# Kernel tuning notes

Hardware: AMD Instinct MI355X
Metric: run time of the kernel (lower is better)

The kernel has to match this reference:

```python
"""Hybrid bidirectional encoder trunk: parallel head groups (Fourier token mixing + multi-head latent attention) + SwiGLU FFN.

Inputs:  x_prompt (BATCH, SEQ, D_MODEL), x_sample (DEC_BATCH, DEC_SEQ, D_MODEL), per-layer weights stacked on a leading DEPTH axis.
Outputs: (y_prompt (BATCH, SEQ, D_MODEL), y_sample (DEC_BATCH, DEC_SEQ, D_MODEL)), same weights for both request groups.
"""
import math
import jax, jax.numpy as jnp
from jax import lax

D_MODEL = 1024
BATCH = 4
SEQ = 8192
DEPTH = 1
DEC_BATCH = 32
DEC_SEQ = 2048

N_FGROUPS = 4
FGROUP_DIM = 64
F_WIDTH = N_FGROUPS * FGROUP_DIM
N_HEADS = 6
QK_NOPE_DIM = 128
QK_ROPE_DIM = 64
V_HEAD_DIM = 128
QK_HEAD_DIM = QK_NOPE_DIM + QK_ROPE_DIM
Q_LORA_RANK = 384
KV_LORA_RANK = 256
ATTN_WIDTH = N_HEADS * V_HEAD_DIM
MIX_WIDTH = F_WIDTH + ATTN_WIDTH
IN_WIDTH = F_WIDTH + Q_LORA_RANK + KV_LORA_RANK + QK_ROPE_DIM
D_FF = ((8 * D_MODEL // 3 + 255) // 256) * 256
ROPE_THETA = 10000.0
EPS = 1e-6
Q_BLOCK = 128
SM_SCALE = 1.0 / math.sqrt(QK_HEAD_DIM)


def rms_norm(x, g):
    xf = x.astype(jnp.float32)
    y = xf * lax.rsqrt(jnp.mean(xf * xf, axis=-1, keepdims=True) + EPS)
    return (y * g.astype(jnp.float32)).astype(x.dtype)


def rope_tables(seq_len):
    inv_freq = 1.0 / (ROPE_THETA ** (jnp.arange(0, QK_ROPE_DIM, 2, dtype=jnp.float32) / QK_ROPE_DIM))
    ang = jnp.arange(seq_len, dtype=jnp.float32)[:, None] * inv_freq[None, :]
    return jnp.cos(ang), jnp.sin(ang)


def apply_rope(x, cos, sin):
    xf = x.astype(jnp.float32)
    x1, x2 = jnp.split(xf, 2, axis=-1)
    return jnp.concatenate([x1 * cos - x2 * sin, x2 * cos + x1 * sin], axis=-1).astype(x.dtype)


def fourier_mix(u):
    b, s, _ = u.shape
    ug = u.reshape(b, s, N_FGROUPS, FGROUP_DIM).astype(jnp.float32)
    f = jnp.fft.fft2(ug, axes=(1, 3), norm="ortho").real
    return f.reshape(b, s, F_WIDTH).astype(u.dtype)


def latent_attention(q_nope, q_rope, k_nope, k_rope, v):
    b, s, h, _ = q_nope.shape
    nb = s // Q_BLOCK
    qn = q_nope.reshape(b, nb, Q_BLOCK, h, QK_NOPE_DIM).swapaxes(0, 1)
    qr = q_rope.reshape(b, nb, Q_BLOCK, h, QK_ROPE_DIM).swapaxes(0, 1)

    def block(args):
        qn_b, qr_b = args
        sc = (jnp.einsum('bqhd,bkhd->bhqk', qn_b, k_nope, preferred_element_type=jnp.float32)
              + jnp.einsum('bqhr,bkr->bhqk', qr_b, k_rope, preferred_element_type=jnp.float32)) * SM_SCALE
        p = jax.nn.softmax(sc, axis=-1)
        return jnp.einsum('bhqk,bkhd->bqhd', p.astype(v.dtype), v)

    o = lax.map(block, (qn, qr))
    return o.swapaxes(0, 1).reshape(b, s, h * V_HEAD_DIM)


def token_mixer(xn, w_in, q_norm_g, w_q_up, kv_norm_g, w_kv_up, w_out):
    b, s, _ = xn.shape
    hcat = xn @ w_in
    o1 = F_WIDTH
    o2 = o1 + Q_LORA_RANK
    o3 = o2 + KV_LORA_RANK
    u_f = hcat[..., :o1]
    c_q = hcat[..., o1:o2]
    c_kv = hcat[..., o2:o3]
    k_rope_raw = hcat[..., o3:]
    y_f = fourier_mix(u_f)
    cos, sin = rope_tables(s)
    q = (rms_norm(c_q, q_norm_g) @ w_q_up).reshape(b, s, N_HEADS, QK_HEAD_DIM)
    q_nope = q[..., :QK_NOPE_DIM]
    q_rope = apply_rope(q[..., QK_NOPE_DIM:], cos[:, None, :], sin[:, None, :])
    kv = (rms_norm(c_kv, kv_norm_g) @ w_kv_up).reshape(b, s, N_HEADS, QK_NOPE_DIM + V_HEAD_DIM)
    k_nope = kv[..., :QK_NOPE_DIM]
    v = kv[..., QK_NOPE_DIM:]
    k_rope = apply_rope(k_rope_raw, cos, sin)
    y_a = latent_attention(q_nope, q_rope, k_nope, k_rope, v)
    return jnp.concatenate([y_f, y_a], axis=-1) @ w_out


def swiglu(xn, w_gate, w_up, w_down):
    return (jax.nn.silu(xn @ w_gate) * (xn @ w_up)) @ w_down


def setup_inputs(seed: int = 0) -> dict:
    key = jax.random.key(seed)
    ks = jax.random.split(key, 16)
    f32 = jnp.float32

    def w(k, shape, fan_in):
        return jax.random.normal(k, shape, f32) * (fan_in ** -0.5)

    def gain(k, shape):
        return 1.0 + 0.02 * jax.random.normal(k, shape, f32)

    return {
        "x_prompt": jax.random.normal(ks[0], (BATCH, SEQ, D_MODEL), f32),
        "x_sample": jax.random.normal(ks[1], (DEC_BATCH, DEC_SEQ, D_MODEL), f32),
        "norm_mix_g": gain(ks[2], (DEPTH, D_MODEL)),
        "w_in": w(ks[3], (DEPTH, D_MODEL, IN_WIDTH), D_MODEL),
        "q_norm_g": gain(ks[4], (DEPTH, Q_LORA_RANK)),
        "w_q_up": w(ks[5], (DEPTH, Q_LORA_RANK, N_HEADS * QK_HEAD_DIM), Q_LORA_RANK),
        "kv_norm_g": gain(ks[6], (DEPTH, KV_LORA_RANK)),
        "w_kv_up": w(ks[7], (DEPTH, KV_LORA_RANK, N_HEADS * (QK_NOPE_DIM + V_HEAD_DIM)), KV_LORA_RANK),
        "w_out": w(ks[8], (DEPTH, MIX_WIDTH, D_MODEL), MIX_WIDTH),
        "norm_ffn_g": gain(ks[9], (DEPTH, D_MODEL)),
        "w_gate": w(ks[10], (DEPTH, D_MODEL, D_FF), D_MODEL),
        "w_up": w(ks[11], (DEPTH, D_MODEL, D_FF), D_MODEL),
        "w_down": w(ks[12], (DEPTH, D_FF, D_MODEL), D_FF),
        "final_norm_g": gain(ks[13], (D_MODEL,)),
    }


def reference(x_prompt, x_sample, norm_mix_g, w_in, q_norm_g, w_q_up, kv_norm_g, w_kv_up, w_out,
              norm_ffn_g, w_gate, w_up, w_down, final_norm_g):
    def trunk(x):
        for l in range(DEPTH):
            x = x + token_mixer(rms_norm(x, norm_mix_g[l]), w_in[l], q_norm_g[l], w_q_up[l],
                                kv_norm_g[l], w_kv_up[l], w_out[l])
            x = x + swiglu(rms_norm(x, norm_ffn_g[l]), w_gate[l], w_up[l], w_down[l])
        return rms_norm(x, final_norm_g)

    y_prompt = trunk(x_prompt)
    y_sample = trunk(x_sample)
    return (y_prompt, y_sample)
```

## Files before the change

kernel.hip:

```cpp
#include <hip/hip_runtime.h>
#include <hip/hip_cooperative_groups.h>
#include <cstdio>
#include <cstdint>
namespace cg = cooperative_groups;

#define LAS __attribute__((address_space(3)))
typedef unsigned short bf16_t;
typedef short bf16x8 __attribute__((ext_vector_type(8)));
typedef short s16x4 __attribute__((ext_vector_type(4)));
typedef float f32x4 __attribute__((ext_vector_type(4)));
typedef float f32x2 __attribute__((ext_vector_type(2)));
typedef float f32x16 __attribute__((ext_vector_type(16)));
typedef unsigned u32x4 __attribute__((ext_vector_type(4)));
typedef unsigned u32x2 __attribute__((ext_vector_type(2)));

constexpr int T = 98304, TP = 32768, SP = 8192, SS = 2048, DM = 1024, DFF = 2816;
constexpr float EPS = 1e-6f;
constexpr int KP = SP / 2 + 128, KS = SS / 2 + 128;
constexpr size_t MiB = 1u << 20;
constexpr size_t OFF_WIN = 0;
constexpr size_t OFF_WQ = OFF_WIN + 1280 * 1024 * 2;
constexpr size_t OFF_WKV = OFF_WQ + 1280 * 384 * 2;
constexpr size_t OFF_WOUT = OFF_WKV + 1536 * 256 * 2;
constexpr size_t OFF_WGU = OFF_WOUT + 1024 * 1024 * 2;
// ... 217 lines not shown
#pragma unroll
      for (int r = 0; r < 4; ++r) { const float* src = xrow(p, t + r);
#pragma unroll
        for (int i = 0; i < 4; ++i) v[r][i] = *(const f32x4*)(src + i * 256 + lane * 4); }
#pragma unroll
      for (int r = 0; r < 4; ++r) { float a = 0.f;
#pragma unroll
        for (int i = 0; i < 4; ++i) a += v[r][i][0] * v[r][i][0] + v[r][i][1] * v[r][i][1] + v[r][i][2] * v[r][i][2] + v[r][i][3] * v[r][i][3];
        ss[r] = a; }
#pragma unroll
      for (int o = 32; o >= 1; o >>= 1) {
#pragma unroll
        for (int r = 0; r < 4; ++r) ss[r] += __shfl_xor(ss[r], o); }
#pragma unroll
      for (int r = 0; r < 4; ++r) { const float rs = __builtin_amdgcn_rsqf(ss[r] * (1.0f / DM) + EPS);
#pragma unroll
        for (int i = 0; i < 4; ++i) *(u32x2*)(xn + (size_t)(t + r) * DM + i * 256 + lane * 4) = pack4(v[r][i] * rs); }
    }
  }
  {
    f32x2* tab = (f32x2*)(ws + OFF_ROPE);
    for (int g = bid * 512 + tid; g < 8192 * 32; g += nb * 512) {
      const int pos = g >> 5, i = g & 31;
      double f = 0.15915494309189535;
      const double r = 0.74989420933245582;
      for (int e = 0; e < i; ++e) f *= r;
      double a = (double)pos * f; a -= __builtin_floor(a);
      const float fr = (float)a;
      tab[g] = (f32x2){__builtin_amdgcn_cosf(fr), __builtin_amdgcn_sinf(fr)};
    }
  }
  {
    LAS float* ctab = (LAS float*)lds;
    if (tid < 64) ctab[tid] = __builtin_amdgcn_cosf((float)tid * (1.0f / 64.0f));
    __syncthreads();
    bf16_t* wt = (bf16_t*)(ws + OFF_WIN);
    for (int g = bid * 512 + tid; g < 512 * 1024; g += nb * 512) {
      const int j = g >> 10, k = g & 1023, part = j >> 8, grp = (j >> 6) & 3, cp = j & 63;
      const float* src = p.w_in + (size_t)k * 960 + grp * 64; float a = 0.f;
      for (int c = 0; c < 64; c += 4) { const f32x4 w = *(const f32x4*)(src + c);
#pragma unroll
        for (int e = 0; e < 4; ++e) a += w[e] * ctab[((c + e) * cp + part * 16) & 63]; }
      wt[(size_t)j * 1024 + k] = f2bf(a * 0.125f * p.norm_mix_g[k]);
    }
    __syncthreads();
  }
  wprep(p, lds, 0, 3, bid, nb, wid_k);
}

constexpr int BK = 64, HTB = 128 * 64 * 2;
__device__ __forceinline__ int lds_byte(int r, int c) { const int st = (r >> 4) * 2 + (c >> 5), rr = r & 15, cc = c & 31, ob = rr * 64 + cc * 2; return st * 1024 + (ob ^ (((ob >> 9) & 1) << 5)); }
__device__ __forceinline__ void stage_rc(int b, int& R, int& C) { const int st = b / 1024, sb = b % 1024, swz = sb ^ (((sb >> 9) & 1) << 5); R = (st >> 1) * 16 + swz / 64; C = (st & 1) * 32 + (swz % 64) / 2; }

struct Unit { const bf16_t* A; const bf16_t* Bt; int lda, ldb, K, epi, pm, pn; };
enum { E_G1 = 0, E_DFT, E_Q, E_KV, E_OUT, E_GU, E_DOWN };

typedef f32x4 Acc[2][2][4][2];

template <int BJ0, int BJ1>
__device__ __forceinline__ void row_ssq_to_lds(const Acc& acc, LAS float* P, int wr, int wc, int fr, int fq) {
#pragma unroll
  for (int ai = 0; ai < 2; ++ai)
#pragma unroll
    for (int m = 0; m < 4; ++m) {
      float s = 0.f;
#pragma unroll
      for (int bj = BJ0; bj < BJ1; ++bj)
#pragma unroll
        for (int n = 0; n < 2; ++n) { const f32x4 x = acc[ai][bj][m][n]; s += (x[0] * x[0] + x[1] * x[1]) + (x[2] * x[2] + x[3] * x[3]); }
      { auto r16 = __builtin_amdgcn_permlane16_swap(__float_as_uint(s), __float_as_uint(s), false, false); s = __uint_as_float(r16[0]) + __uint_as_float(r16[1]); }
      { auto r32 = __builtin_amdgcn_permlane32_swap(__float_as_uint(s), __float_as_uint(s), false, false); s = __uint_as_float(r32[0]) + __uint_as_float(r32[1]); }
      if (fq == 0) P[(ai * 128 + wr * 64 + m * 16 + fr) * 4 + wc] = s;
    }
}

__device__ __forceinline__ u32x4 pack8(f32x4 a, f32x4 b) { u32x4 w; w.x = cvt_pk_bf16(a[0], a[1]); w.y = cvt_pk_bf16(a[2], a[3]); w.z = cvt_pk_bf16(b[0], b[1]); w.w = cvt_pk_bf16(b[2], b[3]); return w; }
template <int EPI>
__device__ __forceinline__ void epilogue(const Params& p, const Unit& u, Acc& acc, LAS char* lds, int tid, int wr, int wc, int fr, int fq) {
  char* ws = p.ws;
  const int brow = u.pm * 256;
  LAS float* P = (LAS float*)(lds + 8 * HTB);
  const int rl0 = wr * 64 + fr;
  const int cl0 = wc * 32 + fq * 8;
  switch (EPI) {
    case E_G1: {
      const int pn = u.pn;
      if (pn < 2) {
        const bool prm = brow < TP; const int S = prm ? SP : SS, tt = prm ? brow : brow - TP, b = tt / S, s0 = tt % S;
        bf16_t* base = (bf16_t*)(ws + (prm ? OFF_UTP : OFF_UTS)) + (size_t)(b * 256) * (2 * S) + pn * S + s0;
        const size_t ldu = 2 * S;
#pragma unroll
        for (int ai = 0; ai < 2; ++ai)
#pragma unroll
          for (int m = 0; m < 4; ++m)
#pragma unroll
            for (int bj = 0; bj < 2; ++bj) *(u32x4*)(base + (size_t)(ai * 128 + rl0 + m * 16) * ldu + bj * 128 + cl0) = pack8(acc[ai][bj][m][0], acc[ai][bj][m][1]);
      } else if (pn == 2) {
        row_ssq_to_lds<0, 2>(acc, P, wr, wc, fr, fq);
        __syncthreads();
        bf16_t* o = (bf16_t*)(ws + OFF_CKV);
#pragma unroll
        for (int ai = 0; ai < 2; ++ai)
#pragma unroll
          for (int m = 0; m < 4; ++m) {
            const int rl = ai * 128 + rl0 + m * 16; const f32x4 q = *(LAS f32x4*)(P + rl * 4);
            const float rs = __builtin_amdgcn_rsqf(((q[0] + q[1]) + (q[2] + q[3])) * (1.0f / 256.0f) + EPS);
#pragma unroll
// ... 55 lines not shown
        for (int m = 0; m < 4; ++m) {
          const int rl = ai * 128 + rl0 + m * 16; const f32x2 sq = *(const f32x2*)(ssq + (size_t)(brow + rl) * 2);
          const float rs = __builtin_amdgcn_rsqf((sq.x + sq.y) * (1.0f / 384.0f) + EPS) * QS;
#pragma unroll
          for (int bj = 0; bj < 2; ++bj) {
            const int g = u.pn * 4 + bj * 2 + (wc >> 1);
            if (g >= 18) continue;
            if (g % 3 == 2) {
              const int i0 = (wc & 1) * 16 + fq * 4; const f32x2* tp = tab + (size_t)(pos0 + rl) * 32 + i0;
              f32x4 lo, hi; const f32x4 x1 = acc[ai][bj][m][0] * rs, x2 = acc[ai][bj][m][1] * rs;
#pragma unroll
              for (int j = 0; j < 4; ++j) { const f32x2 cs = tp[j]; lo[j] = x1[j] * cs.x - x2[j] * cs.y; hi[j] = x2[j] * cs.x + x1[j] * cs.y; }
              bf16_t* q = o + (size_t)(brow + rl) * 1152 + g * 64 + i0;
              *(u32x2*)q = pack4(lo); *(u32x2*)(q + 32) = pack4(hi);
            } else {
              *(u32x4*)(o + (size_t)(brow + rl) * 1152 + u.pn * 256 + bj * 128 + cl0) = pack8(acc[ai][bj][m][0] * rs, acc[ai][bj][m][1] * rs);
            }
          }
        }
    } break;
    case E_KV: {
      bf16_t* ok = (bf16_t*)(ws + OFF_KN); bf16_t* ov = (bf16_t*)(ws + OFF_V);
#pragma unroll
      for (int ai = 0; ai < 2; ++ai)
#pragma unroll
        for (int m = 0; m < 4; ++m) {
          const size_t ro = (size_t)(brow + ai * 128 + rl0 + m * 16) * 768 + u.pn * 128 + cl0;
          *(u32x4*)(ok + ro) = pack8(acc[ai][0][m][0], acc[ai][0][m][1]); *(u32x4*)(ov + ro) = pack8(acc[ai][1][m][0], acc[ai][1][m][1]);
        }
    } break;
    case E_OUT: {
      const float* xb = xrow(p, brow); bf16_t* ob = (bf16_t*)(ws + OFF_X1B) + (size_t)brow * DM;
      f32x4 ra[2][2][2], rb[2][2][2];
#define EO_LOAD(R, B) do { _Pragma("unroll") for (int m = 0; m < 2; ++m) _Pragma("unroll") for (int bj = 0; bj < 2; ++bj) _Pragma("unroll") for (int n = 0; n < 2; ++n) \
        R[m][bj][n] = *(const f32x4*)(xb + (size_t)(((B) >> 1) * 128 + rl0 + (((B) & 1) * 2 + m) * 16) * DM + u.pn * 256 + bj * 128 + cl0 + n * 4); } while (0)
#define EO_PROC(R, B) do { _Pragma("unroll") for (int m = 0; m < 2; ++m) _Pragma("unroll") for (int bj = 0; bj < 2; ++bj) { const int ai_ = (B) >> 1, mm_ = ((B) & 1) * 2 + m; \
        const size_t off = (size_t)(ai_ * 128 + rl0 + mm_ * 16) * DM + u.pn * 256 + bj * 128 + cl0; \
        const f32x4 v0 = acc[ai_][bj][mm_][0] + R[m][bj][0], v1 = acc[ai_][bj][mm_][1] + R[m][bj][1]; acc[ai_][bj][mm_][0] = v0; acc[ai_][bj][mm_][1] = v1; \
        *(u32x4*)(ob + off) = pack8(v0, v1); } } while (0)
#define EO_FENCE() do { asm volatile("" ::: "memory"); __builtin_amdgcn_sched_barrier(0); } while (0)
      EO_LOAD(ra, 0); EO_LOAD(rb, 1); EO_FENCE();
      EO_PROC(ra, 0); EO_FENCE(); EO_LOAD(ra, 2); EO_FENCE();
      EO_PROC(rb, 1); EO_FENCE(); EO_LOAD(rb, 3); EO_FENCE();
      EO_PROC(ra, 2); EO_FENCE();
      EO_PROC(rb, 3); EO_FENCE();
#undef EO_LOAD
#undef EO_PROC
      row_ssq_to_lds<0, 2>(acc, P, wr, wc, fr, fq);
      __syncthreads();
      if (tid < 256) { const f32x4 q = *(LAS f32x4*)(P + tid * 4); ((float*)(ws + OFF_SSQ1))[(size_t)(brow + tid) * 4 + u.pn] = (q[0] + q[1]) + (q[2] + q[3]); }
    } break;
    case E_GU: {
      bf16_t* o = (bf16_t*)(ws + OFF_H);
      const float* ssq = (const float*)(ws + OFF_SSQ1);
#pragma unroll
      for (int ai = 0; ai < 2; ++ai)
#pragma unroll
        for (int m = 0; m < 4; ++m) {
          const int rl = ai * 128 + rl0 + m * 16; const f32x4 sq = *(const f32x4*)(ssq + (size_t)(brow + rl) * 4);
          const float rs = __builtin_amdgcn_rsqf(((sq[0] + sq[1]) + (sq[2] + sq[3])) * (1.0f / DM) + EPS);
          const float rsl = rs * -1.4426950408889634f; u32x4 w;
#pragma unroll
          for (int n = 0; n < 2; ++n)
#pragma unroll
            for (int jp = 0; jp < 2; ++jp) {
              const f32x2 a0 = {acc[ai][0][m][n][2 * jp], acc[ai][0][m][n][2 * jp + 1]}, a1 = {acc[ai][1][m][n][2 * jp], acc[ai][1][m][n][2 * jp + 1]};
              const f32x2 g = a0 * rs, uu = a1 * rs, e2 = a0 * rsl;
              const f32x2 d = (f32x2){__builtin_amdgcn_exp2f(e2.x), __builtin_amdgcn_exp2f(e2.y)} + 1.0f;
              const f32x2 hh = (g * uu) * (f32x2){__builtin_amdgcn_rcpf(d.x), __builtin_amdgcn_rcpf(d.y)};
              w[n * 2 + jp] = cvt_pk_bf16(hh.x, hh.y); }
          *(u32x4*)(o + (size_t)(brow + rl) * DFF + u.pn * 128 + cl0) = w;
        }
    } break;
    default: {
      float* o = p.out + (size_t)brow * DM; const bf16_t* x1b = (const bf16_t*)(ws + OFF_X1B) + (size_t)brow * DM;
      u32x4 ra[2][2], rb[2][2];
#define ED_LOAD(R, B) do { _Pragma("unroll") for (int m = 0; m < 2; ++m) _Pragma("unroll") for (int bj = 0; bj < 2; ++bj) \
        R[m][bj] = *(const u32x4*)(x1b + (size_t)(((B) >> 1) * 128 + rl0 + (((B) & 1) * 2 + m) * 16) * DM + u.pn * 256 + bj * 128 + cl0); } while (0)
#define ED_PROC(R, B) do { _Pragma("unroll") for (int m = 0; m < 2; ++m) _Pragma("unroll") for (int bj = 0; bj < 2; ++bj) { const int ai_ = (B) >> 1, mm_ = ((B) & 1) * 2 + m; const u32x4 w = R[m][bj]; \
        acc[ai_][bj][mm_][0] = acc[ai_][bj][mm_][0] + (f32x4){__uint_as_float(w.x << 16), __uint_as_float(w.x & 0xffff0000u), __uint_as_float(w.y << 16), __uint_as_float(w.y & 0xffff0000u)}; \
        acc[ai_][bj][mm_][1] = acc[ai_][bj][mm_][1] + (f32x4){__uint_as_float(w.z << 16), __uint_as_float(w.z & 0xffff0000u), __uint_as_float(w.w << 16), __uint_as_float(w.w & 0xffff0000u)}; } } while (0)
      ED_LOAD(ra, 0); ED_LOAD(rb, 1); EO_FENCE();
      ED_PROC(ra, 0); EO_FENCE(); ED_LOAD(ra, 2); EO_FENCE();
      ED_PROC(rb, 1); EO_FENCE(); ED_LOAD(rb, 3); EO_FENCE();
      ED_PROC(ra, 2); ED_PROC(rb, 3); EO_FENCE();
#undef ED_LOAD
#undef ED_PROC
      row_ssq_to_lds<0, 2>(acc, P, wr, wc, fr, fq);
      __syncthreads();
      float* ssq = (float*)(ws + OFF_SSQ2);
      unsigned* cnt = (unsigned*)(ws + OFF_CNT) + u.pm * 16;
      if (tid < 256) { const f32x4 q = *(LAS f32x4*)(P + tid * 4);
        __hip_atomic_store(ssq + (size_t)(brow + tid) * 4 + u.pn, (q[0] + q[1]) + (q[2] + q[3]), __ATOMIC_RELAXED, __HIP_MEMORY_SCOPE_AGENT);
        asm volatile("s_waitcnt vmcnt(0)" ::: "memory");
        if ((tid & 63) == 0) __hip_atomic_fetch_add(cnt, 1u, __ATOMIC_RELAXED, __HIP_MEMORY_SCOPE_AGENT); }
      if (__builtin_amdgcn_readfirstlane(tid >> 6) == 0) {
        unsigned spins = 0;
        while ((unsigned)__builtin_amdgcn_readfirstlane(__hip_atomic_load(cnt, __ATOMIC_RELAXED, __HIP_MEMORY_SCOPE_AGENT)) < 16u) { __builtin_amdgcn_s_sleep(2); if (++spins > (1u << 22)) break; }
        __builtin_amdgcn_fence(__ATOMIC_ACQUIRE, "agent");
      }
      asm volatile("s_waitcnt vmcnt(0) lgkmcnt(0)" ::: "memory");
      __syncthreads();
      asm volatile("" ::: "memory"); __builtin_amdgcn_sched_barrier(0);
      int rl0b = rl0, cl0b = cl0; asm volatile("" : "+v"(rl0b), "+v"(cl0b));
      const float* fg = p.final_g + u.pn * 256 + cl0b;
      f32x4 gv[2][2];
#pragma unroll
      for (int bj = 0; bj < 2; ++bj)
#pragma unroll
        for (int n = 0; n < 2; ++n) gv[bj][n] = *(const f32x4*)(fg + bj * 128 + n * 4);
#pragma unroll
      for (int ai = 0; ai < 2; ++ai)
#pragma unroll
// ... 7 lines not shown
          if (m & 1) { asm volatile("" ::: "memory"); __builtin_amdgcn_sched_barrier(0); }
        }
    } break;
  }
}

__device__ __forceinline__ bool reg_map(int NU, int nN, int c, int i, int& pm, int& pn, int& idx_out) {
  const int xcd = c & 7, l = c >> 3, chunk = (NU + 7) >> 3, li = i * 32 + l, idx = xcd * chunk + li;
  if (li >= chunk || idx >= NU) return false;
  const int nig = 8 * nN, gid = idx / nig, r = idx % nig;
  pm = gid * 8 + (r & 7); pn = r >> 3; idx_out = idx; return true;
}
__device__ __forceinline__ bool get_unit(const Params& p, int ph, int c, int i, Unit& u) {
  char* ws = p.ws; int pm, pn, idx;
  switch (ph) {
    case 1: if (!reg_map(384 * 5, 5, c, i, pm, pn, idx)) return false;
      u.A = (const bf16_t*)(ws + OFF_XN) + (size_t)pm * 256 * 1024; u.lda = 1024; u.Bt = (const bf16_t*)(ws + OFF_WIN) + (size_t)pn * 256 * 1024; u.ldb = 1024; u.K = 1024; u.epi = E_G1; u.pm = pm; u.pn = pn;
      if (pn < 2) { const bf16_t* t = u.A; u.A = u.Bt; u.Bt = t; }
      return true;
    case 2: {
      const int xcd = c & 7, l = c >> 3;
      if (l < 17) { if (i > 0) return false;
        const int un = xcd * 17 + l, type = un / 68, r = un % 68, b = r & 3; pm = r >> 2;
        u.A = (const bf16_t*)(ws + OFF_DFTP) + (size_t)pm * 256 * (2 * KP) + type * KP; u.lda = 2 * KP; u.Bt = (const bf16_t*)(ws + OFF_UTFP) + (size_t)b * 256 * (2 * KP) + type * KP; u.ldb = 2 * KP; u.K = KP;
        u.pn = (type * 4 + b) * 4352 + pm * 256; u.pm = 0; }
      else { const int li = (l - 17) + 15 * i; if (li >= 40) return false;
        const int su = xcd * 40 + li, type = su / 160, r = su % 160, b = r / 5; pm = r % 5;
        u.A = (const bf16_t*)(ws + OFF_DFTS) + (size_t)pm * 256 * (2 * KS) + type * KS; u.lda = 2 * KS; u.Bt = (const bf16_t*)(ws + OFF_UTFS) + (size_t)b * 256 * (2 * KS) + type * KS; u.ldb = 2 * KS; u.K = KS;
        u.pn = (type * 32 + b) * 1280 + pm * 256; u.pm = 1; }
      u.epi = E_DFT; return true; }
    case 3: {
      const int NU = 384 * 11, xcd = c & 7, l = c >> 3, chunk = NU / 8, li = i * 32 + l; idx = xcd * chunk + li;
      if (li >= chunk) return false;
      const int gid = idx / 88, r = idx % 88; pm = gid * 8 + (r & 7); pn = r >> 3;
      if (pn < 5) { u.A = (const bf16_t*)(ws + OFF_CQ) + (size_t)pm * 256 * 384; u.lda = 384; u.Bt = (const bf16_t*)(ws + OFF_WQ) + (size_t)pn * 256 * 384; u.ldb = 384; u.K = 384; u.epi = E_Q; u.pn = pn; }
      else { pn -= 5; u.A = (const bf16_t*)(ws + OFF_CKV) + (size_t)pm * 256 * 256; u.lda = 256; u.Bt = (const bf16_t*)(ws + OFF_WKV) + (size_t)pn * 256 * 256; u.ldb = 256; u.K = 256; u.epi = E_KV; u.pn = pn; }
      u.pm = pm; return true; }
    case 4: if (!reg_map(384 * 4, 4, c, i, pm, pn, idx)) return false;
      u.A = (const bf16_t*)(ws + OFF_XN) + (size_t)pm * 256 * 1024; u.lda = 1024; u.Bt = (const bf16_t*)(ws + OFF_WOUT) + (size_t)pn * 256 * 1024; u.ldb = 1024; u.K = 1024; u.epi = E_OUT; u.pm = pm; u.pn = pn; return true;
    case 5: if (!reg_map(384 * 22, 22, c, i, pm, pn, idx)) return false;
      u.A = (const bf16_t*)(ws + OFF_X1B) + (size_t)pm * 256 * 1024; u.lda = 1024; u.Bt = (const bf16_t*)(ws + OFF_WGU) + (size_t)pn * 256 * 1024; u.ldb = 1024; u.K = 1024; u.epi = E_GU; u.pm = pm; u.pn = pn; return true;
    default: if (!reg_map(384 * 4, 4, c, i, pm, pn, idx)) return false;
      u.A = (const bf16_t*)(ws + OFF_H) + (size_t)pm * 256 * DFF; u.lda = DFF; u.Bt = (const bf16_t*)(ws + OFF_WD) + (size_t)pn * 256 * DFF; u.ldb = DFF; u.K = DFF; u.epi = E_DOWN; u.pm = pm; u.pn = pn; return true;
  }
}

__device__ __forceinline__ void dft_combine(const Params& p, int wid_k) {
  const int tid = opaque_tid(wid_k);
  char* ws = p.ws; bf16_t* cat = (bf16_t*)(ws + OFF_XN);
#pragma unroll
  for (int part = 0; part < 2; ++part) {
    const int S = part ? SS : SP, NB = part ? 32 : 4, RP = part ? 1280 : 4352, H = S / 2, t0 = part ? TP : 0;
    const bf16_t* pq = (const bf16_t*)(ws + (part ? OFF_PQS : OFF_PQP));
    const int nitem = NB * (H + 1) * 32, stride = gridDim.x * 512;
    for (int g0 = blockIdx.x * 512 + tid; g0 < nitem; g0 += 4 * stride) {
      u32x4 pw[4], qw[4];
#pragma unroll
      for (int i = 0; i < 4; ++i) { const int g = g0 + i * stride < nitem ? g0 + i * stride : g0; const int c8 = (g & 31) * 8, r = g >> 5, b = r / (H + 1), k = r % (H + 1);
        pw[i] = *(const u32x4*)(pq + ((size_t)(0 * NB + b) * RP + k) * 256 + c8); qw[i] = *(const u32x4*)(pq + ((size_t)(1 * NB + b) * RP + k) * 256 + c8); }
#pragma unroll
      for (int i = 0; i < 4; ++i) { const int g = g0 + i * stride; if (g >= nitem) break;
        const int c8 = (g & 31) * 8, r = g >> 5, b = r / (H + 1), k = r % (H + 1);
        u32x4 ys, yd;
#pragma unroll
        for (int e = 0; e < 4; ++e) { const float p0 = __uint_as_float(pw[i][e] << 16), p1 = __uint_as_float(pw[i][e] & 0xffff0000u), q0 = __uint_as_float(qw[i][e] << 16), q1 = __uint_as_float(qw[i][e] & 0xffff0000u);
          ys[e] = cvt_pk_bf16(p0 + q0, p1 + q1); yd[e] = cvt_pk_bf16(p0 - q0, p1 - q1); }
        *(u32x4*)(cat + (size_t)(t0 + b * S + k) * DM + c8) = ys;
        if (k > 0 && k < H) *(u32x4*)(cat + (size_t)(t0 + b * S + S - k) * DM + c8) = yd; }
    }
  }
}

template <int PH>
__device__ __forceinline__ void gemm_phase(const Params& p, LAS char* lds, int wid_k) {
  const int tid = opaque_tid(wid_k), wid = __builtin_amdgcn_readfirstlane(tid >> 6), lane = tid & 63, wr = wid >> 2, wc = wid & 3, fr = lane & 15, fq = lane >> 4;
  Unit u, nx;
  bool have = get_unit(p, PH, blockIdx.x, 0, u);
  if (!have) return;
  unsigned voffA[2], voffB[2]; const char *gA0, *gA1, *gB0, *gB1;
#define G_SETUP(U) do { int t2_ = opaque_tid(wid_k); _Pragma("unroll") for (int i_ = 0; i_ < 2; ++i_) { int sR_, sC_; stage_rc(t2_ * 16 + i_ * 8192, sR_, sC_); \
      const int rho_ = sR_ & 31, sRb_ = (sR_ & ~31) + 8 * ((rho_ & 15) >> 2) + 4 * (rho_ >> 4) + (rho_ & 3); \
      voffA[i_] = (unsigned)(sR_ * (U).lda + sC_) * 2u; voffB[i_] = (unsigned)(sRb_ * (U).ldb + sC_) * 2u; } \
    gA0 = (const char*)(U).A; gA1 = gA0 + (size_t)128 * (U).lda * 2; gB0 = (const char*)(U).Bt; gB1 = gB0 + (size_t)128 * (U).ldb * 2; } while (0)
  const unsigned ldsw = (unsigned)wid * 1024u;
  const int aoff = lds_byte(wr * 64 + fr, fq * 8), boff = lds_byte(wc * 32 + fr, fq * 8);
#define G_SA(b, h) (((b) * 2 + (h)) * HTB)
#define G_SB(b, h) ((4 + (b) * 2 + (h)) * HTB)
#define G_STAGE(bufoff, gbase, voff, kt) do { _Pragma("unroll") for (int _i = 0; _i < 2; ++_i) \
    __builtin_amdgcn_global_load_lds((const unsigned*)((gbase) + (size_t)(kt) * (BK * 2) + (voff)[_i]), (LAS unsigned*)(lds + (bufoff) + ldsw + _i * 8192), 16, 0, 0); } while (0)
#define G_LDA(dst, b, h) do { _Pragma("unroll") for (int m = 0; m < 4; ++m) _Pragma("unroll") for (int k = 0; k < 2; ++k) dst[m][k] = *(const LAS bf16x8*)(lds + G_SA(b, h) + aoff + m * 2048 + k * 1024); } while (0)
#define G_LDB(dst, b, h) do { _Pragma("unroll") for (int n = 0; n < 2; ++n) _Pragma("unroll") for (int k = 0; k < 2; ++k) dst[n][k] = *(const LAS bf16x8*)(lds + G_SB(b, h) + boff + n * 2048 + k * 1024); } while (0)
#define G_MMA(ai, bj, At, Bt) do { __builtin_amdgcn_s_setprio(1); _Pragma("unroll") for (int m = 0; m < 4; ++m) _Pragma("unroll") for (int n = 0; n < 2; ++n) _Pragma("unroll") for (int k = 0; k < 2; ++k) \
    acc[ai][bj][m][n] = __builtin_amdgcn_mfma_f32_16x16x32_bf16(Bt[n][k], At[m][k], acc[ai][bj][m][n], 0, 0, 0); __builtin_amdgcn_s_setprio(0); } while (0)
#define WAIT_V(n) asm volatile("s_waitcnt vmcnt(" #n ")" ::: "memory")
#define WAIT_L(n) asm volatile("s_waitcnt lgkmcnt(" #n ")" ::: "memory")
#define BAR __builtin_amdgcn_s_barrier()
#define SCHED __builtin_amdgcn_sched_barrier(0)
#define G_PROLOGUE() do { G_STAGE(G_SB(0, 0), gB0, voffB, 0); G_STAGE(G_SA(0, 0), gA0, voffA, 0); G_STAGE(G_SB(0, 1), gB1, voffB, 0); G_STAGE(G_SA(0, 1), gA1, voffA, 0); \
    G_STAGE(G_SB(1, 0), gB0, voffB, 1); G_STAGE(G_SA(1, 0), gA0, voffA, 1); G_STAGE(G_SB(1, 1), gB1, voffB, 1); } while (0)
  G_SETUP(u);
  asm volatile("s_waitcnt vmcnt(0) lgkmcnt(0)" ::: "memory");
  __syncthreads();
  G_PROLOGUE();
  for (int ui = 0; have; ++ui) {
    const int nt = u.K / BK;
    G_SETUP(u);
    Acc acc;
#pragma unroll
    for (int a = 0; a < 2; ++a)
#pragma unroll
      for (int b = 0; b < 2; ++b)
#pragma unroll
        for (int m = 0; m < 4; ++m)
#pragma unroll
          for (int n = 0; n < 2; ++n) acc[a][b][m][n] = (f32x4){0.f, 0.f, 0.f, 0.f};
    bf16x8 At[4][2], B0[2][2], B1[2][2];
    asm volatile("s_waitcnt vmcnt(0) lgkmcnt(0)" ::: "memory");
    __syncthreads();
    if (wr == 1) BAR;
  for (int t = 0; t < nt - 2; t += 2) {
      G_LDB(B0, 0, 0); SCHED; G_LDA(At, 0, 0); G_STAGE(G_SA(1, 1), gA1, voffA, t + 1);
      WAIT_L(8); BAR; WAIT_L(0); G_MMA(0, 0, At, B0); BAR; SCHED;
      G_LDB(B1, 0, 1); G_STAGE(G_SB(0, 0), gB0, voffB, t + 2);
      BAR; WAIT_L(0); G_MMA(0, 1, At, B1); BAR;
      G_LDA(At, 0, 1); G_STAGE(G_SA(0, 0), gA0, voffA, t + 2);
      BAR; WAIT_L(0); G_MMA(1, 0, At, B0); BAR; SCHED;
      G_STAGE(G_SB(0, 1), gB1, voffB, t + 2);
      WAIT_V(6); BAR; G_MMA(1, 1, At, B1); BAR;
      G_LDB(B0, 1, 0); SCHED; G_LDA(At, 1, 0); G_STAGE(G_SA(0, 1), gA1, voffA, t + 2);
      WAIT_L(8); BAR; WAIT_L(0); G_MMA(0, 0, At, B0); BAR; SCHED;
      G_LDB(B1, 1, 1); G_STAGE(G_SB(1, 0), gB0, voffB, t + 3);
      BAR; WAIT_L(0); G_MMA(0, 1, At, B1); BAR;
      G_LDA(At, 1, 1); G_STAGE(G_SA(1, 0), gA0, voffA, t + 3);
      BAR; WAIT_L(0); G_MMA(1, 0, At, B0); BAR; SCHED;
      G_STAGE(G_SB(1, 1), gB1, voffB, t + 3);
      WAIT_V(6); BAR; G_MMA(1, 1, At, B1); BAR;
    }
    { G_LDB(B0, 0, 0); G_LDA(At, 0, 0); G_STAGE(G_SA(1, 1), gA1, voffA, nt - 1);
      BAR; WAIT_L(0); G_MMA(0, 0, At, B0); BAR;
      G_LDB(B1, 0, 1); BAR; WAIT_L(0); G_MMA(0, 1, At, B1); BAR;
      G_LDA(At, 0, 1); WAIT_V(4); BAR; WAIT_L(0); G_MMA(1, 0, At, B0); G_MMA(1, 1, At, B1); BAR; }
    { G_LDB(B0, 1, 0); G_LDA(At, 1, 0); WAIT_V(2); BAR; WAIT_L(0); G_MMA(0, 0, At, B0); BAR;
      G_LDB(B1, 1, 1); WAIT_V(0); BAR; WAIT_L(0); G_MMA(0, 1, At, B1); BAR;
      G_LDA(At, 1, 1); BAR; WAIT_L(0); G_MMA(1, 0, At, B0); G_MMA(1, 1, At, B1); BAR; }
    if (wr == 0) BAR;
    asm volatile("" ::: "memory"); SCHED;
    const bool hn = get_unit(p, PH, blockIdx.x, ui + 1, nx);
    if (hn) { G_SETUP(nx); G_PROLOGUE(); }
    asm volatile("" ::: "memory"); SCHED;
    { int te = opaque_tid(wid_k);
      const int ewid = te >> 6, elane = te & 63, ewr = ewid >> 2, ewc = ewid & 3, efr = elane & 15, efq = elane >> 4;
      if (PH == 1) epilogue<E_G1>(p, u, acc, lds, te, ewr, ewc, efr, efq);
      else if (PH == 2) epilogue<E_DFT>(p, u, acc, lds, te, ewr, ewc, efr, efq);
      else if (PH == 3) { if (u.epi == E_Q) epilogue<E_Q>(p, u, acc, lds, te, ewr, ewc, efr, efq); else epilogue<E_KV>(p, u, acc, lds, te, ewr, ewc, efr, efq); }
      else if (PH == 4) epilogue<E_OUT>(p, u, acc, lds, te, ewr, ewc, efr, efq);
      else if (PH == 5) epilogue<E_GU>(p, u, acc, lds, te, ewr, ewc, efr, efq);
      else epilogue<E_DOWN>(p, u, acc, lds, te, ewr, ewc, efr, efq); }
    u = nx; have = hn;
  }
  asm volatile("s_waitcnt vmcnt(0) lgkmcnt(0)" ::: "memory");
  __syncthreads();
}

constexpr int SHM_V = 64 * 128 * 2, SHM_K = 64 * 192 * 2;
#define KSWZ(row, colB) ((row) * 384 + ((colB) ^ ((((row) >> 1) & 7) << 4)))
#define SBAR() __builtin_amdgcn_sched_barrier(0)
constexpr float THR = 8.0f;
__device__ __forceinline__ int crow(int r, int hi) { return (r & 3) + 8 * (r >> 2) + 4 * hi; }
__device__ __forceinline__ void partialSM(f32x16& p0, f32x16& p1, float& m_reg, float& mn, float& alpha) {
  float pmax = p0[0];
#pragma unroll
  for (int r = 1; r < 16; ++r) pmax = fmaxf(pmax, p0[r]);
#pragma unroll
  for (int r = 0; r < 16; ++r) pmax = fmaxf(pmax, p1[r]);
  { auto rr = __builtin_amdgcn_permlane32_swap(__float_as_uint(pmax), __float_as_uint(pmax), false, false); pmax = fmaxf(__uint_as_float(rr[0]), __uint_as_float(rr[1])); }
  if (__builtin_expect(__all(pmax - m_reg <= THR), 1)) { mn = m_reg; alpha = 1.f; }
  else { mn = fmaxf(m_reg, pmax); alpha = __builtin_amdgcn_exp2f(m_reg - mn); m_reg = mn; }
#pragma unroll
  for (int r = 0; r < 16; ++r) p0[r] = p0[r] - mn;
#pragma unroll
  for (int r = 0; r < 16; ++r) p1[r] = p1[r] - mn;
#pragma unroll
  for (int r = 0; r < 16; ++r) p0[r] = __builtin_amdgcn_exp2f(p0[r]);
}
__device__ __forceinline__ void finishSM(f32x16& p0, f32x16& p1, float alpha, float& l_reg, bf16x8& pa0, bf16x8& pa1, bf16x8& pa2, bf16x8& pa3) {
#pragma unroll
  for (int r = 0; r < 16; ++r) p1[r] = __builtin_amdgcn_exp2f(p1[r]);
  float ps = 0;
#pragma unroll
  for (int r = 0; r < 16; ++r) ps += p0[r];
#pragma unroll
  for (int r = 0; r < 16; ++r) ps += p1[r];
  { auto rr = __builtin_amdgcn_permlane32_swap(__float_as_uint(ps), __float_as_uint(ps), false, false); ps = __uint_as_float(rr[0]) + __uint_as_float(rr[1]); }
  l_reg = l_reg * alpha + ps;
#define PK4(P, BASE, OUT) do { unsigned a0 = cvt_pk_bf16(P[BASE + 0], P[BASE + 1]), a1 = cvt_pk_bf16(P[BASE + 2], P[BASE + 3]);   \
    unsigned b0 = cvt_pk_bf16(P[BASE + 4], P[BASE + 5]), b1 = cvt_pk_bf16(P[BASE + 6], P[BASE + 7]);                              \
    auto r0 = __builtin_amdgcn_permlane32_swap(a0, b0, false, false); auto r1 = __builtin_amdgcn_permlane32_swap(a1, b1, false, false); \
    u32x4 w = {r0[0], r1[0], r0[1], r1[1]}; OUT = *reinterpret_cast<bf16x8*>(&w); } while (0)
  PK4(p0, 0, pa0); PK4(p0, 8, pa1); PK4(p1, 0, pa2); PK4(p1, 8, pa3);
#undef PK4
}
__device__ __forceinline__ int v_st(int k, int c) { const int kk = (k & ~0xC) | ((k & 4) << 1) | ((k & 8) >> 1); return ((kk >> 3) * 4 + (c >> 5)) * 512 + ((kk & 7) * 32 + (c & 31)) * 2; }
__device__ __forceinline__ int v_rd_base(int lane) { return ((lane & 3) << 3) | (((lane >> 2) & 3) << 6) | (((lane >> 4) & 1) << 5) | (((lane >> 5) & 1) << 8); }
constexpr int v_rd_off(int d0, int ks, int half) { return d0 * 512 + ks * 4096 + half * 2048; }
struct VF { s16x4 l0, h0, l1, h1, l2, h2, l3, h3; };
#define TRR(off) __builtin_amdgcn_ds_read_tr16_b64_v4i16((LAS s16x4*)(vb + (off)))
template <int D0> __device__ __forceinline__ void load_vf(VF& f, LAS char* vb) {
  f.l0 = TRR(v_rd_off(D0, 0, 0)); f.h0 = TRR(v_rd_off(D0, 0, 1)); f.l1 = TRR(v_rd_off(D0, 1, 0)); f.h1 = TRR(v_rd_off(D0, 1, 1));
  f.l2 = TRR(v_rd_off(D0, 2, 0)); f.h2 = TRR(v_rd_off(D0, 2, 1)); f.l3 = TRR(v_rd_off(D0, 3, 0)); f.h3 = TRR(v_rd_off(D0, 3, 1));
}
// ... 94 lines not shown
  if (grp == 0) LBAR();
  if (hi == 0) li_l[r32] = l_reg; asm volatile("s_waitcnt lgkmcnt(0)" ::: "memory");
  bf16_t* Ow = Ob + (size_t)(wid * 32) * 1024;
  float rli[16];
#pragma unroll
  for (int r = 0; r < 16; ++r) rli[r] = __builtin_amdgcn_rcpf(li_l[crow(r, hi)]);
  LAS char* ot = lds + 3 * SHM_V + 2 * SHM_K + 2048 + wid * 4096;
#pragma unroll
  for (int d0 = 0; d0 < 4; ++d0) {
#pragma unroll
    for (int r = 0; r < 16; ++r) *(LAS bf16_t*)(ot + crow(r, hi) * 80 + r32 * 2) = f2bf(o[d0][r] * rli[r]);
    asm volatile("s_waitcnt lgkmcnt(0)" ::: "memory");
    u32x4 v0 = *(LAS u32x4*)(ot + (lane >> 2) * 80 + (lane & 3) * 16), v1 = *(LAS u32x4*)(ot + (16 + (lane >> 2)) * 80 + (lane & 3) * 16);
    asm volatile("s_waitcnt lgkmcnt(0)" ::: "memory");
    *(u32x4*)(Ow + (size_t)(lane >> 2) * 1024 + d0 * 32 + (lane & 3) * 8) = v0;
    *(u32x4*)(Ow + (size_t)(16 + (lane >> 2)) * 1024 + d0 * 32 + (lane & 3) * 8) = v1;
  }
#undef SLOAD
#undef SWRITE
#undef SWAIT
#undef RESC
#undef LBAR
#undef LP
}

__device__ __forceinline__ void attn_phase(const Params& p, LAS char* lds, int wid_k) {
  char* ws = p.ws; const int c = blockIdx.x, xcd = c & 7, l = c >> 3;
  const bf16_t* Q = (const bf16_t*)(ws + OFF_Q); const bf16_t* Kn = (const bf16_t*)(ws + OFF_KN); const bf16_t* Kr = (const bf16_t*)(ws + OFF_KR); const bf16_t* V = (const bf16_t*)(ws + OFF_V);
  bf16_t* cat = (bf16_t*)(ws + OFF_XN);
  for (int i = 0; i < 9; ++i) {
    int b, h, t0, seq, tq;
    if (i < 3) { const int bh = i * 8 + xcd; b = bh / 6; h = bh % 6; seq = SP; t0 = b * SP; tq = t0 + l * 256; }
    else { const int bh = ((i - 3) * 8 + xcd) * 4 + (l >> 3); b = bh / 6; h = bh % 6; seq = SS; t0 = TP + b * SS; tq = t0 + (l & 7) * 256; }
    attn_unit(Q + (size_t)tq * 1152 + h * 192, Kn + (size_t)t0 * 768 + h * 128, Kr + (size_t)t0 * 64, V + (size_t)t0 * 768 + h * 128, cat + (size_t)tq * 1024 + 256 + h * 128, seq, lds, wid_k);
  }
}

constexpr int SHM_BYTES = 136 * 1024;

__global__ void __launch_bounds__(512) fwd_megakernel(Params p) {
  extern __shared__ __attribute__((aligned(16))) char shm_[];
  LAS char* lds = (LAS char*)shm_;
  cg::grid_group grid = cg::this_grid();
  const int wid_k = __builtin_amdgcn_readfirstlane((int)threadIdx.x >> 6);
  volatile LAS unsigned* xst = (volatile LAS unsigned*)(lds + SHM_BYTES - 16);
  if (opaque_tid(wid_k) == 0) { xst[0] = 0u; xst[1] = 0u; }
  __syncthreads();
  XcdBarrier xb = xcd_barrier_post((unsigned*)(p.ws + OFF_BAR), xst, wid_k);
  phaseA(p, lds, wid_k);
  if (p.ws == nullptr) grid.sync();
  xcd_barrier(xb, wid_k);
#ifndef NO_P1
  gemm_phase<1>(p, lds, wid_k);
  { const int l_ = blockIdx.x >> 3; if (l_ >= 16) { const int bk_ = (blockIdx.x & 7) * 16 + (l_ - 16); dft_gen(p, bk_, 128, wid_k); wprep(p, lds, 3, 4, bk_, 128, wid_k); wprep(p, lds, 5, 6, bk_, 128, wid_k); } }
#endif
  xcd_barrier(xb, wid_k);
#ifndef NO_P2
  dft_fold(p, wid_k);
  xcd_barrier(xb, wid_k);
  gemm_phase<2>(p, lds, wid_k);
  { const int l_ = blockIdx.x >> 3; if (l_ >= 17) wprep(p, lds, 4, 5, (blockIdx.x & 7) * 15 + (l_ - 17), 120, wid_k); }
#endif
  xcd_barrier(xb, wid_k);
#ifndef NO_P3
  dft_combine(p, wid_k);
  gemm_phase<3>(p, lds, wid_k);
#endif
  xcd_barrier(xb, wid_k);
#ifndef NO_ATTN
  attn_phase(p, lds, wid_k);
#endif
  xcd_barrier(xb, wid_k);
#ifndef NO_P4
  gemm_phase<4>(p, lds, wid_k);
#endif
  xcd_barrier(xb, wid_k);
#ifndef NO_P5
  gemm_phase<5>(p, lds, wid_k);
#endif
  xcd_barrier(xb, wid_k);
#ifndef NO_P6
  gemm_phase<6>(p, lds, wid_k);
#endif
}

extern "C" void kernel_launch(void* const* d_in, const int* in_sizes, int n_in, void* d_out, int out_size, void* d_ws, size_t ws_size, hipStream_t stream) {
  if (n_in != 14 || ws_size < WS_NEED || out_size != T * DM) { fprintf(stderr, "kernel_launch: unexpected shapes (n_in %d, ws %zu, out %d)\n", n_in, ws_size, out_size); return; }
  static int grid_blocks = 0;
  if (!grid_blocks) {
    hipFuncSetAttribute((const void*)fwd_megakernel, hipFuncAttributeMaxDynamicSharedMemorySize, SHM_BYTES);
    int dev = 0, cus = 0, per_cu = 0;
    hipGetDevice(&dev);
    hipDeviceGetAttribute(&cus, hipDeviceAttributeMultiprocessorCount, dev);
    hipOccupancyMaxActiveBlocksPerMultiprocessor(&per_cu, fwd_megakernel, 512, SHM_BYTES);
    if (per_cu < 1) { fprintf(stderr, "kernel_launch: occupancy 0\n"); return; }
    grid_blocks = cus < 256 ? cus : 256;
    if (grid_blocks != 256) fprintf(stderr, "kernel_launch: warning: %d CUs\n", cus);
  }
  Params p{};
  p.x_prompt = (const float*)d_in[0]; p.x_sample = (const float*)d_in[1]; p.norm_mix_g = (const float*)d_in[2]; p.w_in = (const float*)d_in[3];
  p.q_norm_g = (const float*)d_in[4]; p.w_q_up = (const float*)d_in[5]; p.kv_norm_g = (const float*)d_in[6]; p.w_kv_up = (const float*)d_in[7];
  p.w_out = (const float*)d_in[8]; p.norm_ffn_g = (const float*)d_in[9]; p.w_gate = (const float*)d_in[10]; p.w_up = (const float*)d_in[11];
  p.w_down = (const float*)d_in[12]; p.final_g = (const float*)d_in[13];
  p.out = (float*)d_out; p.ws = (char*)d_ws;
  (void)hipMemsetAsync((char*)d_ws + OFF_BAR, 0, 16384 + 384 * 64, stream);
  void* args[] = {&p};
  hipError_t e = hipLaunchCooperativeKernel((void*)fwd_megakernel, dim3(grid_blocks), dim3(512), args, SHM_BYTES, stream);
  if (e != hipSuccess) fprintf(stderr, "cooperative launch failed: %s (grid %d)\n", hipGetErrorString(e), grid_blocks);
}
```

Baseline: 4.447 ms.

## Precompute GU row rsqrt into double-buffered LDS and rebalance weight prep

In the gate/up GEMM phase, the per-row RMS-norm scale is now computed once per unit from the sum-of-squares buffer. It is stored in a double-buffered LDS slot, and the next unit's values are prefetched during the current unit's epilogue, so the epilogue no longer does per-row global loads and rsqrt. The dft_combine loop drops its 4-way batched load unrolling in favour of a simple grid-stride loop. Weight preparation for stages 3–5 moves entirely to the idle blocks after gemm phase 2 instead of being split across phases 1 and 2. This changes load balance between phases and adds some LDS use and register pressure.

```diff
diff --git a/kernel.hip b/kernel.hip
--- a/kernel.hip
+++ b/kernel.hip
@@ -293,7 +293,7 @@
 __device__ __forceinline__ int lds_byte(int r, int c) { const int st = (r >> 4) * 2 + (c >> 5), rr = r & 15, cc = c & 31, ob = rr * 64 + cc * 2; return st * 1024 + (ob ^ (((ob >> 9) & 1) << 5)); }
 __device__ __forceinline__ void stage_rc(int b, int& R, int& C) { const int st = b / 1024, sb = b % 1024, swz = sb ^ (((sb >> 9) & 1) << 5); R = (st >> 1) * 16 + swz / 64; C = (st & 1) * 32 + (swz % 64) / 2; }
 
-struct Unit { const bf16_t* A; const bf16_t* Bt; int lda, ldb, K, epi, pm, pn; };
+struct Unit { const bf16_t* A; const bf16_t* Bt; int lda, ldb, K, epi, pm, pn, aux; };
 enum { E_G1 = 0, E_DFT, E_Q, E_KV, E_OUT, E_GU, E_DOWN };
 
 typedef f32x4 Acc[2][2][4][2];
@@ -455,13 +455,12 @@
     } break;
     case E_GU: {
       bf16_t* o = (bf16_t*)(ws + OFF_H);
-      const float* ssq = (const float*)(ws + OFF_SSQ1);
 #pragma unroll
       for (int ai = 0; ai < 2; ++ai)
 #pragma unroll
         for (int m = 0; m < 4; ++m) {
-          const int rl = ai * 128 + rl0 + m * 16; const f32x4 sq = *(const f32x4*)(ssq + (size_t)(brow + rl) * 4);
-          const float rs = __builtin_amdgcn_rsqf(((sq[0] + sq[1]) + (sq[2] + sq[3])) * (1.0f / DM) + EPS);
+          const int rl = ai * 128 + rl0 + m * 16;
+          const float rs = ((const LAS float*)(lds + u.aux))[rl];
           const float rsl = rs * -1.4426950408889634f; u32x4 w;
 #pragma unroll
           for (int n = 0; n < 2; ++n)
@@ -575,21 +574,17 @@
   for (int part = 0; part < 2; ++part) {
     const int S = part ? SS : SP, NB = part ? 32 : 4, RP = part ? 1280 : 4352, H = S / 2, t0 = part ? TP : 0;
     const bf16_t* pq = (const bf16_t*)(ws + (part ? OFF_PQS : OFF_PQP));
-    const int nitem = NB * (H + 1) * 32, stride = gridDim.x * 512;
-    for (int g0 = blockIdx.x * 512 + tid; g0 < nitem; g0 += 4 * stride) {
-      u32x4 pw[4], qw[4];
-#pragma unroll
-      for (int i = 0; i < 4; ++i) { const int g = g0 + i * stride < nitem ? g0 + i * stride : g0; const int c8 = (g & 31) * 8, r = g >> 5, b = r / (H + 1), k = r % (H + 1);
-        pw[i] = *(const u32x4*)(pq + ((size_t)(0 * NB + b) * RP + k) * 256 + c8); qw[i] = *(const u32x4*)(pq + ((size_t)(1 * NB + b) * RP + k) * 256 + c8); }
-#pragma unroll
-      for (int i = 0; i < 4; ++i) { const int g = g0 + i * stride; if (g >= nitem) break;
-        const int c8 = (g & 31) * 8, r = g >> 5, b = r / (H + 1), k = r % (H + 1);
-        u32x4 ys, yd;
-#pragma unroll
-        for (int e = 0; e < 4; ++e) { const float p0 = __uint_as_float(pw[i][e] << 16), p1 = __uint_as_float(pw[i][e] & 0xffff0000u), q0 = __uint_as_float(qw[i][e] << 16), q1 = __uint_as_float(qw[i][e] & 0xffff0000u);
-          ys[e] = cvt_pk_bf16(p0 + q0, p1 + q1); yd[e] = cvt_pk_bf16(p0 - q0, p1 - q1); }
-        *(u32x4*)(cat + (size_t)(t0 + b * S + k) * DM + c8) = ys;
-        if (k > 0 && k < H) *(u32x4*)(cat + (size_t)(t0 + b * S + S - k) * DM + c8) = yd; }
+    const int nitem = NB * (H + 1) * 32;
+    for (int g = blockIdx.x * 512 + tid; g < nitem; g += gridDim.x * 512) {
+      const int c8 = (g & 31) * 8, r = g >> 5, b = r / (H + 1), k = r % (H + 1);
+      const u32x4 pw = *(const u32x4*)(pq + ((size_t)(0 * NB + b) * RP + k) * 256 + c8);
+      const u32x4 qw = *(const u32x4*)(pq + ((size_t)(1 * NB + b) * RP + k) * 256 + c8);
+      u32x4 ys, yd;
+#pragma unroll
+      for (int e = 0; e < 4; ++e) { const float p0 = __uint_as_float(pw[e] << 16), p1 = __uint_as_float(pw[e] & 0xffff0000u), q0 = __uint_as_float(qw[e] << 16), q1 = __uint_as_float(qw[e] & 0xffff0000u);
+        ys[e] = cvt_pk_bf16(p0 + q0, p1 + q1); yd[e] = cvt_pk_bf16(p0 - q0, p1 - q1); }
+      *(u32x4*)(cat + (size_t)(t0 + b * S + k) * DM + c8) = ys;
+      if (k > 0 && k < H) *(u32x4*)(cat + (size_t)(t0 + b * S + S - k) * DM + c8) = yd;
     }
   }
 }
@@ -625,6 +620,11 @@
   asm volatile("s_waitcnt vmcnt(0) lgkmcnt(0)" ::: "memory");
   __syncthreads();
   G_PROLOGUE();
+  constexpr int RR_OFF = 8 * HTB + 4096;
+  int rbuf = 0;
+  if (PH == 5) { const int t0_ = opaque_tid(wid_k);
+    if (t0_ < 256) { const f32x4 q = *(const f32x4*)((const float*)(p.ws + OFF_SSQ1) + (size_t)(u.pm * 256 + t0_) * 4);
+      ((LAS float*)(lds + RR_OFF))[t0_] = __builtin_amdgcn_rsqf(((q[0] + q[1]) + (q[2] + q[3])) * (1.0f / DM) + EPS); } }
   for (int ui = 0; have; ++ui) {
     const int nt = u.K / BK;
     G_SETUP(u);
@@ -670,6 +670,9 @@
     asm volatile("" ::: "memory"); SCHED;
     const bool hn = get_unit(p, PH, blockIdx.x, ui + 1, nx);
     if (hn) { G_SETUP(nx); G_PROLOGUE(); }
+    f32x4 nq = {0.f, 0.f, 0.f, 0.f};
+    if (PH == 5 && hn) { const int t1_ = opaque_tid(wid_k); if (t1_ < 256) nq = *(const f32x4*)((const float*)(p.ws + OFF_SSQ1) + (size_t)(nx.pm * 256 + t1_) * 4); }
+    u.aux = RR_OFF + rbuf * 1024;
     asm volatile("" ::: "memory"); SCHED;
     { int te = opaque_tid(wid_k);
       const int ewid = te >> 6, elane = te & 63, ewr = ewid >> 2, ewc = ewid & 3, efr = elane & 15, efq = elane >> 4;
@@ -678,7 +681,9 @@
       else if (PH == 3) { if (u.epi == E_Q) epilogue<E_Q>(p, u, acc, lds, te, ewr, ewc, efr, efq); else epilogue<E_KV>(p, u, acc, lds, te, ewr, ewc, efr, efq); }
       else if (PH == 4) epilogue<E_OUT>(p, u, acc, lds, te, ewr, ewc, efr, efq);
       else if (PH == 5) epilogue<E_GU>(p, u, acc, lds, te, ewr, ewc, efr, efq);
-      else epilogue<E_DOWN>(p, u, acc, lds, te, ewr, ewc, efr, efq); }
+      else epilogue<E_DOWN>(p, u, acc, lds, te, ewr, ewc, efr, efq);
+      if (PH == 5 && hn && te < 256) ((LAS float*)(lds + RR_OFF + (rbuf ^ 1) * 1024))[te] = __builtin_amdgcn_rsqf(((nq[0] + nq[1]) + (nq[2] + nq[3])) * (1.0f / DM) + EPS); }
+    rbuf ^= 1;
     u = nx; have = hn;
   }
   asm volatile("s_waitcnt vmcnt(0) lgkmcnt(0)" ::: "memory");
@@ -879,14 +884,14 @@
   xcd_barrier(xb, wid_k);
 #ifndef NO_P1
   gemm_phase<1>(p, lds, wid_k);
-  { const int l_ = blockIdx.x >> 3; if (l_ >= 16) { const int bk_ = (blockIdx.x & 7) * 16 + (l_ - 16); dft_gen(p, bk_, 128, wid_k); wprep(p, lds, 3, 4, bk_, 128, wid_k); wprep(p, lds, 5, 6, bk_, 128, wid_k); } }
+  { const int l_ = blockIdx.x >> 3; if (l_ >= 16) dft_gen(p, (blockIdx.x & 7) * 16 + (l_ - 16), 128, wid_k); }
 #endif
   xcd_barrier(xb, wid_k);
 #ifndef NO_P2
   dft_fold(p, wid_k);
   xcd_barrier(xb, wid_k);
   gemm_phase<2>(p, lds, wid_k);
-  { const int l_ = blockIdx.x >> 3; if (l_ >= 17) wprep(p, lds, 4, 5, (blockIdx.x & 7) * 15 + (l_ - 17), 120, wid_k); }
+  { const int l_ = blockIdx.x >> 3; if (l_ >= 17) wprep(p, lds, 3, 6, (blockIdx.x & 7) * 15 + (l_ - 17), 120, wid_k); }
 #endif
   xcd_barrier(xb, wid_k);
 #ifndef NO_P3
```

Measured after the change: 4.434 ms (median of 2 runs). No clear change (-0.3%).
